# Kernel optimization log

Hardware: AMD Instinct MI355X
Metric: run time of the kernel (lower is better)

The kernel has to match this reference:

```python
import jax, jax.numpy as jnp
from jax import lax
import numpy as np

D_MODEL = 1024
BATCH = 8
SEQ = 4096
DEPTH = 4

HEAD_DIM = 64
N_HEADS_GROUP = 4
GROUP_WIDTH = N_HEADS_GROUP * HEAD_DIM
N_MIXERS = 4
D_MIX = N_MIXERS * GROUP_WIDTH
D_PLE = 256

RWKV_DECAY_RANK = 32
RWKV_ICL_RANK = 32
RWKV_GATE_RANK = 64
RWKV_GN_EPS = 64e-5
RWKV_WIDTHS = (GROUP_WIDTH, GROUP_WIDTH, GROUP_WIDTH, RWKV_DECAY_RANK, RWKV_ICL_RANK, RWKV_GATE_RANK)
D_IN_A = 3 * GROUP_WIDTH + RWKV_DECAY_RANK + RWKV_ICL_RANK + RWKV_GATE_RANK

GLA_KEY_DIM = 32
GLA_QK_WIDTH = N_HEADS_GROUP * GLA_KEY_DIM
GLA_GATE_RANK = 16
GLA_TAU = 16.0
GLA_CHUNK = 64
GLA_WIDTHS = (GLA_QK_WIDTH, GLA_QK_WIDTH, GROUP_WIDTH, GLA_GATE_RANK, GROUP_WIDTH)
D_IN_B = 2 * GLA_QK_WIDTH + 2 * GROUP_WIDTH + GLA_GATE_RANK

MLSTM_CONV = 4
MLSTM_CHUNK = 64
MLSTM_WIDTHS = (GROUP_WIDTH, GROUP_WIDTH, GROUP_WIDTH, GROUP_WIDTH, N_HEADS_GROUP, N_HEADS_GROUP)
D_IN_C = 4 * GROUP_WIDTH + 2 * N_HEADS_GROUP

MLA_Q_RANK = 256
MLA_KV_RANK = 128
MLA_NOPE = 64
MLA_ROPE = 32
MLA_V = HEAD_DIM
MLA_WIDTHS = (MLA_Q_RANK, MLA_KV_RANK, MLA_ROPE)
D_IN_D = MLA_Q_RANK + MLA_KV_RANK + MLA_ROPE
ROPE_THETA = 10000.0
ATTN_BLOCK = 128

D_IN = D_IN_A + D_IN_B + D_IN_C + D_IN_D

N_EXPERT_GROUPS = 4
EXPERTS_PER_GROUP = 8
N_EXPERTS = N_EXPERT_GROUPS * EXPERTS_PER_GROUP
TOP_K = 2
D_EXPERT = 512
MOE_BLOCK = 256

DN_ALPHA = (2.0 * DEPTH) ** 0.25
DN_BETA = (8.0 * DEPTH) ** -0.25
LN_EPS = 1e-5
NORM_EPS = 1e-6


def split_last(t, widths):
    return jnp.split(t, np.cumsum(widths)[:-1].tolist(), axis=-1)


def heads(t, d):
    return t.reshape(t.shape[:-1] + (t.shape[-1] // d, d))


def layer_norm(x, g, b, eps):
    xf = x.astype(jnp.float32)
    xc = xf - jnp.mean(xf, axis=-1, keepdims=True)
    y = xc * lax.rsqrt(jnp.mean(xc * xc, axis=-1, keepdims=True) + eps) * g
    if b is not None:
        y = y + b
    return y.astype(x.dtype)


def rms_norm(x, g, eps):
    xf = x.astype(jnp.float32)
    return (xf * lax.rsqrt(jnp.mean(xf * xf, axis=-1, keepdims=True) + eps) * g).astype(x.dtype)


def token_shift(x):
    return jnp.pad(x, ((0, 0), (1, 0), (0, 0)))[:, :-1]


def causal_depthwise_conv(x, w, b):
    width, ch = w.shape
    y = lax.conv_general_dilated(x, w[:, None, :].astype(x.dtype), window_strides=(1,),
                                 padding=((width - 1, 0),), dimension_numbers=('NWC', 'WIO', 'NWC'),
                                 feature_group_count=ch)
    return y + b


def rope_cos_sin(positions):
    inv_freq = ROPE_THETA ** (-jnp.arange(0, MLA_ROPE, 2, dtype=jnp.float32) / MLA_ROPE)
    ang = positions.astype(jnp.float32)[..., None] * inv_freq
    return jnp.cos(ang), jnp.sin(ang)


def apply_rope(x, cos, sin):
    x1, x2 = jnp.split(x, 2, axis=-1)
    return jnp.concatenate([x1 * cos - x2 * sin, x1 * sin + x2 * cos], axis=-1).astype(x.dtype)


def rwkv7_scan(r, w, k, v, a, b):
    bsz, _, nh, n = r.shape

    def step(state, inp):
        r_t, w_t, k_t, v_t, a_t, b_t = inp
        sa = jnp.einsum('bhvk,bhk->bhv', state, a_t)
        state = state * w_t[:, :, None, :] + sa[..., None] * b_t[:, :, None, :] + v_t[..., None] * k_t[:, :, None, :]
        return state, jnp.einsum('bhvk,bhk->bhv', state, r_t)

    seq = tuple(jnp.moveaxis(t, 1, 0) for t in (r, w, k, v, a, b))
    _, y = lax.scan(step, jnp.zeros((bsz, nh, n, n), jnp.float32), seq)
    return jnp.moveaxis(y, 0, 1)


def rwkv7_group(u, mu, w0, w_up, a0, a_up, g_up, k_k, k_a, r_k, gn_g, gn_b):
    bsz, s, _ = u.shape
    u = u + (token_shift(u) - u) * mu
    r, k, v, wd, ad, gd = split_last(u, RWKV_WIDTHS)
    log_neg_logw = -jax.nn.softplus(-(w0 + jnp.tanh(wd) @ w_up)) - 0.5
    decay = jnp.exp(-jnp.exp(log_neg_logw.astype(jnp.float32)))
    a = jax.nn.sigmoid(a0 + ad @ a_up)
    g = jax.nn.sigmoid(gd) @ g_up
    kk = heads(k * k_k, HEAD_DIM).astype(jnp.float32)
    kk = kk / jnp.maximum(jnp.sqrt(jnp.sum(kk * kk, axis=-1, keepdims=True)), 1e-12)
    k = k * (1.0 + (a - 1.0) * k_a)
    rh, kh, vh, ah = (heads(t, HEAD_DIM).astype(jnp.float32) for t in (r, k, v, a))
    y = rwkv7_scan(rh, heads(decay, HEAD_DIM), kh, vh, -kk, kk * ah)
    y = layer_norm(y, gn_g.reshape(N_HEADS_GROUP, HEAD_DIM), gn_b.reshape(N_HEADS_GROUP, HEAD_DIM), RWKV_GN_EPS)
    y = y + jnp.sum(rh * kh * r_k, axis=-1, keepdims=True) * vh
    return (y.reshape(bsz, s, GROUP_WIDTH) * g).astype(u.dtype)


def gla_chunked(q, k, v, log_a):
    bsz, s, nh, dk = q.shape
    dv = v.shape[-1]
    n = s // GLA_CHUNK

    def chunks(t):
        return jnp.moveaxis(t.astype(jnp.float32).reshape(bsz, n, GLA_CHUNK, nh, t.shape[-1]), 1, 0)

    causal = jnp.tril(jnp.ones((GLA_CHUNK, GLA_CHUNK), dtype=bool))[None, :, :, None, None]

    def step(state, inp):
        qc, kc, vc, lac = inp
        b = jnp.cumsum(lac, axis=1)
        rel = jnp.exp(jnp.where(causal, b[:, :, None] - b[:, None, :], -jnp.inf))
        scores = jnp.einsum('bihd,bjhd,bijhd->bhij', qc, kc, rel)
        o = jnp.einsum('bhij,bjhv->bihv', scores, vc) + jnp.einsum('bihd,bhdv->bihv', qc * jnp.exp(b), state)
        b_end = b[:, -1]
        state = state * jnp.exp(b_end)[..., None] + jnp.einsum('bjhd,bjhv->bhdv', kc * jnp.exp(b_end[:, None] - b), vc)
        return state, o

    _, o = lax.scan(step, jnp.zeros((bsz, nh, dk, dv), jnp.float32), (chunks(q), chunks(k), chunks(v), chunks(log_a)))
    return jnp.moveaxis(o, 0, 1).reshape(bsz, s, nh, dv)


def gla_group(u, alpha_up, alpha_b, norm_g):
    bsz, s, _ = u.shape
    q, k, v, ad, gate = split_last(u, GLA_WIDTHS)
    log_a = jax.nn.log_sigmoid((ad @ alpha_up + alpha_b).astype(jnp.float32)) / GLA_TAU
    o = gla_chunked(heads(q, GLA_KEY_DIM) * GLA_KEY_DIM ** -0.5, heads(k, GLA_KEY_DIM),
                    heads(v, HEAD_DIM), heads(log_a, GLA_KEY_DIM))
    o = rms_norm(o, norm_g.reshape(N_HEADS_GROUP, HEAD_DIM), NORM_EPS)
    return (o.reshape(bsz, s, GROUP_WIDTH) * jax.nn.silu(gate)).astype(u.dtype)


def mlstm_chunked(q, k, v, log_i, log_f):
    bsz, s, nh, d = q.shape
    c = MLSTM_CHUNK
    n = s // c

    def chunks(t):
        return jnp.moveaxis(t.reshape((bsz, n, c) + t.shape[2:]), 1, 0)

    causal = jnp.tril(jnp.ones((c, c), dtype=bool))

    def step(carry, inp):
        mem, nrm, m = carry
        qc, kc, vc, li, lf = inp
        li = jnp.swapaxes(li, 1, 2)
        f_cum = jnp.cumsum(jnp.swapaxes(lf, 1, 2), axis=-1)
        log_w = jnp.where(causal, f_cum[..., :, None] - f_cum[..., None, :] + li[..., None, :], -jnp.inf)
        log_carry = f_cum + m[..., None]
        m_row = jnp.maximum(jnp.max(log_w, axis=-1), log_carry)
        sc = jnp.einsum('bihd,bjhd->bhij', qc, kc) * jnp.exp(log_w - m_row[..., None])
        w_c = jnp.exp(log_carry - m_row)
        num = jnp.einsum('bhij,bjhd->bhid', sc, vc) + w_c[..., None] * jnp.einsum('bihd,bhde->bhie', qc, mem)
        den = jnp.sum(sc, axis=-1) + w_c * jnp.einsum('bihd,bhd->bhi', qc, nrm)
        h = num / jnp.maximum(jnp.abs(den), jnp.exp(-m_row))[..., None]
        f_end = f_cum[..., -1]
        log_kv = f_end[..., None] - f_cum + li
        m_new = jnp.maximum(f_end + m, jnp.max(log_kv, axis=-1))
        kw = jnp.exp(log_kv - m_new[..., None])
        carry_decay = jnp.exp(f_end + m - m_new)
        mem = carry_decay[..., None, None] * mem + jnp.einsum('bhj,bjhd,bjhe->bhde', kw, kc, vc)
        nrm = carry_decay[..., None] * nrm + jnp.einsum('bhj,bjhd->bhd', kw, kc)
        return (mem, nrm, m_new), jnp.swapaxes(h, 1, 2)

    init = (jnp.zeros((bsz, nh, d, d), jnp.float32), jnp.zeros((bsz, nh, d), jnp.float32),
            jnp.zeros((bsz, nh), jnp.float32))
    _, h = lax.scan(step, init, tuple(chunks(t) for t in (q, k, v, log_i, log_f)))
    return jnp.moveaxis(h, 0, 1).reshape(bsz, s, nh, d)


def mlstm_group(u, conv_w, conv_b, i_b, f_b, norm_g):
    bsz, s, _ = u.shape
    q, k, v, o, ig, fg = split_last(u, MLSTM_WIDTHS)
    qk = jax.nn.silu(causal_depthwise_conv(jnp.concatenate([q, k], axis=-1), conv_w, conv_b))
    q, k = jnp.split(qk, 2, axis=-1)
    log_i = (ig + i_b).astype(jnp.float32)
    log_f = jax.nn.log_sigmoid((fg + f_b).astype(jnp.float32))
    h = mlstm_chunked(heads(q, HEAD_DIM).astype(jnp.float32),
                      heads(k, HEAD_DIM).astype(jnp.float32) * HEAD_DIM ** -0.5,
                      heads(v, HEAD_DIM).astype(jnp.float32), log_i, log_f)
    h = layer_norm(h, norm_g.reshape(N_HEADS_GROUP, HEAD_DIM), None, LN_EPS)
    return (h.reshape(bsz, s, GROUP_WIDTH) * jax.nn.sigmoid(o)).astype(u.dtype)


def mla_group(u, cos, sin, q_norm_g, w_uq, kv_norm_g, w_ukv):
    bsz, s, _ = u.shape
    cq, ckv, kr = split_last(u, MLA_WIDTHS)
    q = heads(rms_norm(cq, q_norm_g, NORM_EPS) @ w_uq, MLA_NOPE + MLA_ROPE)
    kv = heads(rms_norm(ckv, kv_norm_g, NORM_EPS) @ w_ukv, MLA_NOPE + MLA_V)
    q_nope, q_rope = jnp.split(q, [MLA_NOPE], axis=-1)
    k_nope, v = jnp.split(kv, [MLA_NOPE], axis=-1)
# ... rest of the reference not shown
```

## Files before the change

### kernel.hip

```cpp
#ifndef CPU_TEST
#include <hip/hip_runtime.h>
#include <cstdio>
#include <cstdint>
#define HD __device__ __forceinline__
#define HDM __device__ __forceinline__
#define LANES 64
#else
#include <cmath>
#include <cstdio>
#include <cstdint>
#include <cstring>
#include <algorithm>
#define HD static inline
#define HDM inline
#define LANES 1
#endif

#define ONE_LAUNCH 1
#ifndef CFG_SMALL
constexpr int BATCH = 8, SEQ = 4096, DM = 1024, DEPTH = 4, DPLE = 256, DEXP = 512;
#else
constexpr int BATCH = 2, SEQ = 256, DM = 128, DEPTH = 2, DPLE = 32, DEXP = 128;
#endif
constexpr int T = BATCH * SEQ;
// ... 17 lines not shown
typedef unsigned short bf16_t;
HD float bf2f(bf16_t h) { unsigned u = (unsigned)h << 16; return __builtin_bit_cast(float, u); }
HD bf16_t f2bf(float f) { unsigned u = __builtin_bit_cast(unsigned, f); return (bf16_t)((u + 0x7fffu + ((u >> 16) & 1u)) >> 16); }
#ifndef CPU_TEST
HD unsigned pk2(float lo, float hi) { typedef float f2_t __attribute__((ext_vector_type(2))); typedef __bf16 b2_t __attribute__((ext_vector_type(2)));
    f2_t v = {lo, hi}; b2_t b = __builtin_convertvector(v, b2_t); return __builtin_bit_cast(unsigned, b); }
#else
HD unsigned pk2(float lo, float hi) { return (unsigned)f2bf(lo) | ((unsigned)f2bf(hi) << 16); }
#endif
typedef float f4v __attribute__((vector_size(16)));
typedef unsigned u4v __attribute__((vector_size(16)));
HD void ld8bf(const bf16_t* p, float* o) { const u4v w = *(const u4v*)p;
    for (int j = 0; j < 4; ++j) { o[2 * j] = __builtin_bit_cast(float, w[j] << 16); o[2 * j + 1] = __builtin_bit_cast(float, w[j] & 0xffff0000u); } }
HD void st8bf(bf16_t* p, const float* a) { u4v w; for (int j = 0; j < 4; ++j) w[j] = pk2(a[2 * j], a[2 * j + 1]); *(u4v*)p = w; }

constexpr size_t MiB = (size_t)1 << 20;
constexpr size_t al256(size_t x) { return (x + 255) & ~(size_t)255; }
constexpr size_t WS_CTL = 0, CTL_BYTES = 1 * MiB;
constexpr size_t WS_WIN = WS_CTL + CTL_BYTES;
constexpr size_t WS_WOUT = WS_WIN + al256((size_t)DINP * DM * 2);
constexpr size_t WS_WPG = WS_WOUT + al256((size_t)DM * DMIX * 2);
constexpr size_t WS_WP = WS_WPG + al256((size_t)DM * DM * 2);
constexpr size_t WS_WGU = WS_WP + al256((size_t)DM * DPLE * 2);
constexpr size_t WS_WD = WS_WGU + al256((size_t)NEXP * 2 * DEXP * DM * 2);
constexpr size_t WS_X = WS_WD + al256((size_t)NEXP * DM * DEXP * 2);
constexpr size_t WS_XB = WS_X + al256((size_t)T * DM * 4);
constexpr size_t WS_U = WS_XB + al256((size_t)T * DM * 2);
constexpr size_t WS_MIX = WS_U + al256((size_t)T * DINP * 2);
constexpr size_t WS_PB = WS_MIX + al256((size_t)T * DMIX * 2);
constexpr size_t WS_WUQ = WS_PB + al256((size_t)T * DPLE * 2);
constexpr size_t WS_WUKV = WS_WUQ + al256((size_t)512 * 256 * 2);
constexpr size_t WS_ROPE = WS_WUKV + al256((size_t)512 * 256 * 2);
constexpr size_t WS_RSTD = WS_ROPE + al256((size_t)T * 32 * 4);
constexpr size_t WS_SCR = WS_RSTD + al256((size_t)T * 2 * 4);
constexpr size_t TV = al256((size_t)T * GW * 4);
constexpr size_t WS_RW_R = WS_SCR, WS_RW_W = WS_RW_R + TV, WS_RW_K = WS_RW_W + TV, WS_RW_V = WS_RW_K + TV, WS_RW_A = WS_RW_V + TV,
                 WS_RW_B = WS_RW_A + TV, WS_RW_G = WS_RW_B + TV;
constexpr size_t WS_RW_PL = WS_RW_R, WS_RW_RY = WS_RW_R + (size_t)16 * MiB;
constexpr size_t WS_RW_QG = WS_RW_W, WS_RW_Y0 = WS_RW_K, WS_RW_GC = WS_RW_V;
static_assert(TV >= (size_t)32 * MiB || T < 32768, "chunk buffers alias the f32 field region");
constexpr size_t WS_YA = WS_RW_G + TV, WS_YB = WS_YA + TV, WS_YC = WS_YB + TV;
constexpr size_t WS_DEN = WS_YC + TV;
constexpr size_t WS_QK = WS_DEN + al256((size_t)T * 4 * 4);
constexpr size_t WS_GA = WS_QK + al256((size_t)T * 512 * 4);
constexpr size_t WS_LG = WS_GA + al256((size_t)T * 128 * 4);
constexpr size_t WS_AQ = WS_LG + al256((size_t)T * 8 * 4);
constexpr size_t WS_AK = WS_AQ + al256((size_t)T * 384 * 2);
constexpr size_t WS_AV = WS_AK + al256((size_t)T * 384 * 2);
constexpr size_t WS_RW_GG = WS_AV + al256((size_t)T * 256 * 2);
constexpr size_t WS_RW_VS = WS_RW_GG + al256((size_t)T * 256 * 2);
constexpr size_t WS_RW_BON = WS_RW_VS + al256((size_t)T * 256 * 2);
constexpr size_t WS_GLA_BLOB = WS_QK;
constexpr size_t WS_ML_BLOB = WS_RW_A;
constexpr size_t WS_MIXER_END = WS_RW_BON + al256((size_t)T * 4 * 4);
constexpr size_t WS_XG = WS_SCR;
constexpr size_t WS_H = WS_XG + al256((size_t)MAXROWS * DM * 2);
constexpr size_t WS_YBUF = WS_H + al256((size_t)MAXROWS * DEXP * 2);
constexpr size_t WS_PP = WS_YBUF + al256((size_t)2 * T * DM * 2);
constexpr size_t WS_TOKINFO = WS_PP + al256((size_t)T * DM * 2);
constexpr size_t WS_LIST = WS_TOKINFO + al256((size_t)T * 16);
constexpr size_t WS_ROWINFO = WS_LIST + al256((size_t)NEXP * T * 4);
constexpr size_t WS_ROWGATE = WS_ROWINFO + al256((size_t)MAXROWS * 4);
constexpr size_t WS_MOE_END = WS_ROWGATE + al256((size_t)MAXROWS * 4);
constexpr size_t WS_END = WS_MIXER_END > WS_MOE_END ? WS_MIXER_END : WS_MOE_END;
constexpr int CW_BAR = 4096;
constexpr int CW_ATT = 8192;
constexpr int CW_CNT = 16384;

struct Ctx {
    const void* in[N_IN];
    float* out;
    unsigned char* ws;
};
#ifndef CPU_TEST
typedef const __attribute__((address_space(4))) Ctx& CtxRef;
#else
typedef CtxRef CtxRef;
#endif
#define INF(i) ((const float*)C.in[i])
#define WSP(T_, off) ((T_*)(C.ws + (off)))

#ifndef CPU_TEST
HD float dpp_f(float v, int sel) { const int x = __builtin_bit_cast(int, v); int y;
    if (sel == 0) y = __builtin_amdgcn_update_dpp(0, x, 0xB1, 0xF, 0xF, true);
    else if (sel == 1) y = __builtin_amdgcn_update_dpp(0, x, 0x4E, 0xF, 0xF, true);
    else if (sel == 2) y = __builtin_amdgcn_update_dpp(0, x, 0x141, 0xF, 0xF, true);
    else y = __builtin_amdgcn_update_dpp(0, x, 0x140, 0xF, 0xF, true);
    return __builtin_bit_cast(float, y); }
HD float wave_sum(float v) {
    v += dpp_f(v, 0); v += dpp_f(v, 1); v += dpp_f(v, 2); v += dpp_f(v, 3);
    const int x = __builtin_bit_cast(int, v);
    return (__builtin_bit_cast(float, __builtin_amdgcn_readlane(x, 0)) + __builtin_bit_cast(float, __builtin_amdgcn_readlane(x, 16))) +
           (__builtin_bit_cast(float, __builtin_amdgcn_readlane(x, 32)) + __builtin_bit_cast(float, __builtin_amdgcn_readlane(x, 48))); }
HD float wave_max(float v) {
    v = fmaxf(v, dpp_f(v, 0)); v = fmaxf(v, dpp_f(v, 1)); v = fmaxf(v, dpp_f(v, 2)); v = fmaxf(v, dpp_f(v, 3));
    const int x = __builtin_bit_cast(int, v);
    return fmaxf(fmaxf(__builtin_bit_cast(float, __builtin_amdgcn_readlane(x, 0)), __builtin_bit_cast(float, __builtin_amdgcn_readlane(x, 16))),
                 fmaxf(__builtin_bit_cast(float, __builtin_amdgcn_readlane(x, 32)), __builtin_bit_cast(float, __builtin_amdgcn_readlane(x, 48)))); }
HD unsigned atom_add(unsigned* p, unsigned v) { return atomicAdd(p, v); }
#define WSYNC() __builtin_amdgcn_wave_barrier(); asm volatile("s_waitcnt lgkmcnt(0)" ::: "memory")
typedef __attribute__((address_space(3))) float* wsh_t;
#else
HD float wave_sum(float v) { return v; }
HD float wave_max(float v) { return v; }
HD unsigned atom_add(unsigned* p, unsigned v) { unsigned o = *p; *p += v; return o; }
#define WSYNC()
typedef float* wsh_t;
#endif
HD float sigmoidf_(float x) { return 1.f / (1.f + expf(-x)); }
#ifndef CPU_TEST
HD float softplusf_(float x) { return x > 15.f ? x : __logf(1.f + __expf(x)); }
#else
HD float softplusf_(float x) { return x > 20.f ? x : (x < -20.f ? expf(x) : log1pf(expf(x))); }
#endif
HD float siluf_(float x) { return x * sigmoidf_(x); }

HD int rowmap(int mode, int n) { return mode == 0 ? n : (mode == 1 ? (n >> 7) * 256 + (n & 127) : (n >> 7) * 256 + 128 + (n & 127)); }
HD void transpose_item(const float* W, int K, int N, int ldw, bf16_t* WT, int ldk, int mode, int item, int lane, wsh_t scr) {
    const int nblk = (N + 31) / 32, kb = item / nblk, nb = item % nblk, k0 = 64 * kb, n0 = 32 * nb;
    for (int idx = lane; idx < 2048; idx += LANES) { const int kk = idx >> 5, nn = idx & 31; const int n = n0 + nn;
        scr[kk * 33 + nn] = (n < N) ? W[(size_t)(k0 + kk) * ldw + n] : 0.f; }
    WSYNC();
    for (int idx = lane; idx < 256; idx += LANES) { const int n = idx >> 3, c = idx & 7;
        unsigned o[4];
        for (int j = 0; j < 4; ++j) o[j] = pk2(scr[(8 * c + 2 * j) * 33 + n], scr[(8 * c + 2 * j + 1) * 33 + n]);
        unsigned* dst = (unsigned*)(WT + (size_t)rowmap(mode, n0 + n) * ldk + k0 + 8 * c);
        dst[0] = o[0]; dst[1] = o[1]; dst[2] = o[2]; dst[3] = o[3]; }
    WSYNC();
}
HD void stage_convert(CtxRef C, int l, int gw, int ngw, int lane, wsh_t scr) {
    constexpr int NB_IN = DINP / 32;
    constexpr int I_IN = (DM / 64) * NB_IN, I_OUT = (DMIX / 64) * (DM / 32), I_PG = (DM / 64) * (DM / 32), I_PW = (DPLE / 64 > 0 ? DPLE / 64 : 1) * (DM / 32);
    constexpr int I_G1 = (DM / 64) * (DEXP / 32), I_D1 = (DEXP / 64) * (DM / 32);
    constexpr int NIT = I_IN + I_OUT + I_PG + I_PW + NEXP * (2 * I_G1 + I_D1);
    static_assert(DPLE % 32 == 0 && DEXP % 64 == 0, "shapes");
    for (int it = gw; it < NIT; it += ngw) {
        int r = it;
        if (r < I_IN) {
            const int nblk = NB_IN, kb = r / nblk, nb = r % nblk, k0 = 64 * kb, n0 = 32 * nb;
            const float* W = INF(I_WIN) + (size_t)l * DM * DIN; bf16_t* WT = WSP(bf16_t, WS_WIN);
            for (int idx = lane; idx < 2048; idx += LANES) { const int kk = idx >> 5, nn = idx & 31; const int n = n0 + nn;
                scr[kk * 33 + nn] = (n < DIN) ? W[(size_t)(k0 + kk) * DIN + n] : 0.f; }
            WSYNC();
            for (int idx = lane; idx < 256; idx += LANES) { const int n = idx >> 3, c = idx & 7; unsigned o[4];
                for (int j = 0; j < 4; ++j) o[j] = pk2(scr[(8 * c + 2 * j) * 33 + n], scr[(8 * c + 2 * j + 1) * 33 + n]);
                unsigned* dst = (unsigned*)(WT + (size_t)(n0 + n) * DM + k0 + 8 * c); dst[0] = o[0]; dst[1] = o[1]; dst[2] = o[2]; dst[3] = o[3]; }
            WSYNC();
            continue; }
        r -= I_IN;
        if (r < I_OUT) { transpose_item(INF(I_WOUT) + (size_t)l * DMIX * DM, DMIX, DM, DM, WSP(bf16_t, WS_WOUT), DMIX, 0, r, lane, scr); continue; } r -= I_OUT;
        if (r < I_PG) { transpose_item(INF(I_PLEG) + (size_t)l * DM * DM, DM, DM, DM, WSP(bf16_t, WS_WPG), DM, 0, r, lane, scr); continue; } r -= I_PG;
        if (r < I_PW) {
            if (DPLE >= 64) transpose_item(INF(I_PLEW) + (size_t)l * DPLE * DM, DPLE, DM, DM, WSP(bf16_t, WS_WP), DPLE, 0, r, lane, scr);
            continue; } r -= I_PW;
        const int e = r / (2 * I_G1 + I_D1); r -= e * (2 * I_G1 + I_D1);
        if (r < I_G1) { transpose_item(INF(I_WG) + ((size_t)l * NEXP + e) * DM * DEXP, DM, DEXP, DEXP, WSP(bf16_t, WS_WGU) + (size_t)e * 2 * DEXP * DM, DM, 1, r, lane, scr); continue; } r -= I_G1;
        if (r < I_G1) { transpose_item(INF(I_WU) + ((size_t)l * NEXP + e) * DM * DEXP, DM, DEXP, DEXP, WSP(bf16_t, WS_WGU) + (size_t)e * 2 * DEXP * DM, DM, 2, r, lane, scr); continue; } r -= I_G1;
        transpose_item(INF(I_WD) + ((size_t)l * NEXP + e) * DEXP * DM, DEXP, DM, DM, WSP(bf16_t, WS_WD) + (size_t)e * DM * DEXP, DEXP, 0, r, lane, scr);
    }
    {   const float* wq = INF(I_WUQ) + (size_t)l * 256 * 384; const float* gq = INF(I_QNG) + l * 256; bf16_t* o = WSP(bf16_t, WS_WUQ);
        for (int i = gw * LANES + lane; i < 512 * 256; i += ngw * LANES) { const int n = i >> 8, k = i & 255; o[i] = f2bf(n < 384 ? gq[k] * wq[(size_t)k * 384 + n] : 0.f); }
        const float* wk = INF(I_WUKV) + (size_t)l * 128 * 512; const float* gk = INF(I_KVNG) + l * 128; bf16_t* o2 = WSP(bf16_t, WS_WUKV);
        for (int i = gw * LANES + lane; i < 512 * 256; i += ngw * LANES) { const int n = i >> 8, k = i & 255; o2[i] = f2bf(k < 128 ? gk[k] * wk[(size_t)k * 512 + n] : 0.f); } }
    if (l == 0) {
        const int* pos = (const int*)C.in[I_POS]; float* rt = WSP(float, WS_ROPE);
        for (int i = gw * LANES + lane; i < T * 16; i += ngw * LANES) { const int t = i >> 4, f = i & 15; const float ang = (float)pos[t] * powf(10000.f, -(float)f / 16.f);
            rt[(size_t)t * 32 + f] = cosf(ang); rt[(size_t)t * 32 + 16 + f] = sinf(ang); } }
    {   const float* p = INF(I_P) + (size_t)l * T * DPLE; bf16_t* pb = WSP(bf16_t, WS_PB);
        const size_t n4 = (size_t)T * DPLE / 4;
        for (size_t i = (size_t)gw * LANES + lane; i < n4; i += (size_t)ngw * LANES) {
            const float* s = p + 4 * i; unsigned* d = (unsigned*)(pb + 4 * i); d[0] = pk2(s[0], s[1]); d[1] = pk2(s[2], s[3]); } }
    if (l == 0) { const float* x = INF(I_X); bf16_t* xb = WSP(bf16_t, WS_XB);
        const size_t n4 = (size_t)T * DM / 4;
        for (size_t i = (size_t)gw * LANES + lane; i < n4; i += (size_t)ngw * LANES) {
            const float* s = x + 4 * i; unsigned* d = (unsigned*)(xb + 4 * i); d[0] = pk2(s[0], s[1]); d[1] = pk2(s[2], s[3]); } }
#ifdef CFG_SMALL
    if (DPLE < 64) {
        const float* W = INF(I_PLEW) + (size_t)l * DPLE * DM; bf16_t* WT = WSP(bf16_t, WS_WP);
        for (int i = gw * LANES + lane; i < DPLE * DM; i += ngw * LANES) { const int k = i / DM, n = i % DM; WT[(size_t)n * DPLE + k] = f2bf(W[i]); } }
#endif
}

HD float ubf(const bf16_t* u, int t, int c) { return bf2f(u[(size_t)t * DINP + c]); }
HD void stage_prep(CtxRef C, int l, int gw, int ngw, int lane, wsh_t sh) {
    const bf16_t* u = WSP(bf16_t, WS_U);
    const float* mu = INF(I_MU) + l * DINA; const float* w0 = INF(I_W0) + l * GW; const float* wup = INF(I_WUP) + l * 32 * GW;
    const float* a0 = INF(I_A0) + l * GW; const float* aup = INF(I_AUP) + l * 32 * GW; const float* gup = INF(I_GUP) + l * 64 * GW;
    const float* kkw = INF(I_KK) + l * GW; const float* kaw = INF(I_KA) + l * GW;
    const float* glaup = INF(I_GLA_UP) + l * 16 * 128; const float* glab = INF(I_GLA_B) + l * 128;
    const float* convw = INF(I_CONVW) + l * 4 * 512; const float* convb = INF(I_CONVB) + l * 512;
    const float* ib = INF(I_IB) + l * 4; const float* fb = INF(I_FB) + l * 4;
    const float* qng = INF(I_QNG) + l * 256; const float* wuq = INF(I_WUQ) + (size_t)l * 256 * 384;
    const float* kvng = INF(I_KVNG) + l * 128; const float* wukv = INF(I_WUKV) + (size_t)l * 128 * 512;
    const int* pos = (const int*)C.in[I_POS];
    float* oR = WSP(float, WS_RW_R); float* oW = WSP(float, WS_RW_W); float* oK = WSP(float, WS_RW_K); float* oV = WSP(float, WS_RW_V);
    float* oA = WSP(float, WS_RW_A); float* oB = WSP(float, WS_RW_B); float* oG = WSP(float, WS_RW_G);
// ... 927 lines not shown

#define GLA_FETCH(c) do { const size_t t_ = tb + (size_t)(c) * 64 + lane; const bf16_t* ur = u + t_ * DINP; \
        pa0 = *(const u32x4*)(ur + UB_AD); pa1 = *(const u32x4*)(ur + UB_AD + 8); pq = *(const u32x2*)(ur + UB_Q + h * 32 + 4 * w); pk = *(const u32x2*)(ur + UB_K + h * 32 + 4 * w); \
        pv = *(const u32x4*)(u + (tb + (size_t)(c) * 64 + vtok) * DINP + UB_V + h * 64 + vpart * 8); } while (0)
#define GLA_PREP(buf) do { ATT_LAS unsigned char* B_ = lds + (buf) * L::BUF; \
        float adv[16]; _Pragma("unroll") for (int j = 0; j < 4; ++j) { adv[2 * j] = bfl(pa0[j]); adv[2 * j + 1] = bfh(pa0[j]); adv[8 + 2 * j] = bfl(pa1[j]); adv[9 + 2 * j] = bfh(pa1[j]); } \
        const float qv[4] = {bfl(pq[0]), bfh(pq[0]), bfl(pq[1]), bfh(pq[1])}, kv[4] = {bfl(pk[0]), bfh(pk[0]), bfl(pk[1]), bfh(pk[1])}; \
        float qo[4], ko[4]; \
        _Pragma("unroll") for (int d = 0; d < 4; ++d) { float z = ab[d]; _Pragma("unroll") for (int j = 0; j < 16; ++j) z += adv[j] * aup[j * 128 + d]; \
            const float la = -softplusf_(-z) * (1.f / 16.f); const float bc = scan64(la, lane); const float be = __builtin_bit_cast(float, __builtin_amdgcn_readlane(__builtin_bit_cast(int, bc), 63)); \
            qo[d] = qv[d] * __expf(bc) * 0.17677669529663687f; ko[d] = kv[d] * __expf(-bc); const float kh = kv[d] * __expf(be - bc); \
            ((ATT_LAS unsigned short*)(B_ + L::OFF_KH))[(4 * w + d) * PT + lane] = f2bf(kh); \
            if (lane == 63) ((ATT_LAS float*)(B_ + L::OFF_DEC))[4 * w + d] = __expf(be); } \
        *(ATT_LAS u32x2*)(B_ + L::OFF_Q + (lane * L::PQ + 4 * w) * 2) = (u32x2){cvtpk(qo[0], qo[1]), cvtpk(qo[2], qo[3])}; \
        *(ATT_LAS u32x2*)(B_ + L::OFF_K + (lane * L::PQ + 4 * w) * 2) = (u32x2){cvtpk(ko[0], ko[1]), cvtpk(ko[2], ko[3])}; \
        vt_write(B_, L::OFF_VT, vtok, vpart, pv); } while (0)
#define ML_FETCH(c) do { const int s_ = (c) * 64 + lane; const bf16_t* ur = u + (tb + s_) * DINP; \
        _Pragma("unroll") for (int j = 0; j < 4; ++j) { const bool ok = s_ - 3 + j >= 0; const bf16_t* up = ur + (ptrdiff_t)(j - 3) * DINP; \
            xq[j] = ok ? *(const u32x4*)(up + UC_Q + h * 64 + 8 * w) : (u32x4){0u, 0u, 0u, 0u}; xk[j] = ok ? *(const u32x4*)(up + UC_K + h * 64 + 8 * w) : (u32x4){0u, 0u, 0u, 0u}; } \
        pg = *(const u32x4*)(ur + UC_IG); pv = *(const u32x4*)(u + (tb + (size_t)(c) * 64 + vtok) * DINP + UC_V + h * 64 + vpart * 8); } while (0)
#define ML_PREP(buf) do { ATT_LAS unsigned char* B_ = lds + (buf) * L::BUF; \
        const unsigned gi_ = pg[h >> 1], gf_ = pg[2 + (h >> 1)]; const float ig = ((h & 1) ? bfh(gi_) : bfl(gi_)) + ibias; const float lf = -softplusf_(-(((h & 1) ? bfh(gf_) : bfl(gf_)) + fbias)); \
        const float F = scan64(lf, lane); const float Fe = __builtin_bit_cast(float, __builtin_amdgcn_readlane(__builtin_bit_cast(int, F), 63)); const float eF = __expf(F), wk = __expf(ig - F) * 0.125f, wkh = __expf(Fe - F + ig) * 0.125f; \
        float qo[8], ko[8]; \
        _Pragma("unroll") for (int ch = 0; ch < 8; ++ch) { float yq = cb[ch], yk = cb[256 + ch]; \
            _Pragma("unroll") for (int j = 0; j < 4; ++j) { const unsigned wq_ = xq[j][ch >> 1], wk_ = xk[j][ch >> 1]; \
                yq += cw[j * 512 + ch] * ((ch & 1) ? bfh(wq_) : bfl(wq_)); yk += cw[j * 512 + 256 + ch] * ((ch & 1) ? bfh(wk_) : bfl(wk_)); } \
            const float sq = siluf_(yq), sk = siluf_(yk); qo[ch] = sq * eF; ko[ch] = sk * wk; \
            ((ATT_LAS unsigned short*)(B_ + L::OFF_KH))[(8 * w + ch) * PT + lane] = f2bf(sk * wkh); } \
        *(ATT_LAS u32x4*)(B_ + L::OFF_Q + (lane * L::PQ + 8 * w) * 2) = (u32x4){cvtpk(qo[0], qo[1]), cvtpk(qo[2], qo[3]), cvtpk(qo[4], qo[5]), cvtpk(qo[6], qo[7])}; \
        *(ATT_LAS u32x4*)(B_ + L::OFF_K + (lane * L::PQ + 8 * w) * 2) = (u32x4){cvtpk(ko[0], ko[1]), cvtpk(ko[2], ko[3]), cvtpk(ko[4], ko[5]), cvtpk(ko[6], ko[7])}; \
        if (w == 0) ((ATT_LAS float*)(B_ + L::OFF_DEC))[lane] = __expf(Fe); \
        vt_write(B_, L::OFF_VT, vtok, vpart, pv); } while (0)
template <int MIX> __device__ __forceinline__ void stage1_units(ATT_LAS unsigned char* lds, CtxRef C, int l, int first, int stride) {
    typedef Lay<(MIX == 0 ? 32 : 64), (MIX == 0 ? 64 : 96)> L;
    int tid = threadIdx.x; asm volatile("" : "+v"(tid));
    const int lane = tid & 63, w = __builtin_amdgcn_readfirstlane(tid >> 6);
    const bf16_t* u = WSP(bf16_t, WS_U);
    const int vtok = tid >> 3, vpart = tid & 7;
    unsigned char* blobs = C.ws + (MIX == 0 ? WS_GLA_BLOB : WS_ML_BLOB);
    if (MIX == 1) { for (int i = tid; i < 32 * PT; i += 512) ((ATT_LAS unsigned short*)(lds + L::OFF_VT))[64 * PT + i] = (i < PT) ? (unsigned short)0x3f80 : (unsigned short)0; }
    constexpr int NC = SEQ / 64, NV = L::BUF / 16;
    for (int uu = first; uu < BATCH * NH * NC; uu += stride) {
        const int bh = uu / NC, c = uu % NC, h = bh & 3; const size_t tb = (size_t)(bh >> 2) * SEQ;
        if (MIX == 0) { const float* aup = INF(I_GLA_UP) + l * 16 * 128 + h * 32 + 4 * w; const float* ab = INF(I_GLA_B) + l * 128 + h * 32 + 4 * w;
            u32x4 pa0, pa1, pv; u32x2 pq, pk; GLA_FETCH(c); GLA_PREP(0); }
        else { const float* cw = INF(I_CONVW) + l * 4 * 512 + h * 64 + 8 * w; const float* cb = INF(I_CONVB) + l * 512 + h * 64 + 8 * w; const float ibias = INF(I_IB)[l * 4 + h], fbias = INF(I_FB)[l * 4 + h];
            u32x4 xq[4], xk[4], pg, pv; ML_FETCH(c); ML_PREP(0); }
        BAR_LDS();
        u32x4* dst = (u32x4*)(blobs + (size_t)uu * L::BUF);
        for (int i = tid; i < NV; i += 512) dst[i] = *(ATT_LAS const u32x4*)(lds + i * 16);
        BAR_LDS();
    }
}
template <int MIX> __device__ __forceinline__ void stage2_run(ATT_LAS unsigned char* lds, CtxRef C, int b, int h) {
    typedef Lay<(MIX == 0 ? 32 : 64), (MIX == 0 ? 64 : 96)> L;
    constexpr int DK = (MIX == 0 ? 32 : 64), NDV = (MIX == 0 ? 64 : 96), NCW = (MIX == 0 ? 4 : 6);
    int tid = threadIdx.x; asm volatile("" : "+v"(tid));
    const int lane = tid & 63, w = __builtin_amdgcn_readfirstlane(tid >> 6), r32 = lane & 31, hi = lane >> 5;
    constexpr int NC = SEQ / 64, NV = L::BUF / 16, NI = (NV + 511) / 512;
    const unsigned char* blobs = C.ws + (MIX == 0 ? WS_GLA_BLOB : WS_ML_BLOB) + (size_t)(b * 4 + h) * NC * L::BUF;
    float* Y = WSP(float, (MIX == 0 ? WS_YB : WS_YC)); float* DEN = WSP(float, WS_DEN);
    const size_t tb = (size_t)b * SEQ;
    f32x16 H[DK / 32], O;
#pragma unroll
    for (int d = 0; d < DK / 32; ++d)
#pragma unroll
        for (int r = 0; r < 16; ++r) H[d][r] = 0.f;
    const int ib = (MIX == 0) ? (w >> 1) : (w / 3), dvb = (MIX == 0) ? (w & 1) : (w % 3);
    u32x4 s0[NI], s1[NI];
#define LB_FETCH(S, c) do { const u32x4* src_ = (const u32x4*)(blobs + (size_t)(c) * L::BUF); _Pragma("unroll") for (int i = 0; i < NI; ++i) { const int ix = tid + 512 * i; if (ix < NV) S[i] = src_[ix]; } } while (0)
#define LB_WRITE(S, buf) do { _Pragma("unroll") for (int i = 0; i < NI; ++i) { const int ix = tid + 512 * i; if (ix < NV) *(ATT_LAS u32x4*)(lds + (buf) * L::BUF + ix * 16) = S[i]; } } while (0)
#define LB_STEP(c, SW) do { \
        if (w < NCW) { compute<DK, NDV>(lds + ((c) & 1) * L::BUF, ib, dvb, r32, hi, H, O); \
            const size_t t0 = tb + (size_t)(c) * 64 + 32 * ib; \
            if (MIX == 0 || dvb < 2) { float* yo = Y + t0 * GW + h * 64 + 32 * dvb + r32; _Pragma("unroll") for (int r = 0; r < 16; ++r) yo[(size_t)crow(r, hi) * GW] = O[r]; } \
            else if (r32 == 0) { _Pragma("unroll") for (int r = 0; r < 16; ++r) DEN[(t0 + crow(r, hi)) * 4 + h] = O[r]; } } \
        if ((c) + 1 < NC) { LB_WRITE(SW, ((c) + 1) & 1); if ((c) + 3 < NC) LB_FETCH(SW, (c) + 3); } \
        BAR_LDS(); } while (0)
    LB_FETCH(s0, 0); LB_FETCH(s1, 1); LB_WRITE(s0, 0); LB_FETCH(s0, 2);
    BAR_LDS();
    for (int c = 0; c < NC; c += 2) { LB_STEP(c, s1); LB_STEP(c + 1, s0); }
#undef LB_FETCH
#undef LB_WRITE
#undef LB_STEP
}
#undef GLA_FETCH
#undef GLA_PREP
#undef ML_FETCH
#undef ML_PREP
#undef MF32
}
#endif

#ifndef CPU_TEST
namespace rwk {
constexpr int NB = 16;
constexpr int VEC = 6 * 64;
constexpr int BUFB = NB * VEC * 4;
__device__ __forceinline__ float dpp_add(float v, int ctrl_sel) {
    int x = __builtin_bit_cast(int, v), y;
    if (ctrl_sel == 0) y = __builtin_amdgcn_update_dpp(0, x, 0xB1, 0xF, 0xF, true);
    else if (ctrl_sel == 1) y = __builtin_amdgcn_update_dpp(0, x, 0x4E, 0xF, 0xF, true);
    else if (ctrl_sel == 2) y = __builtin_amdgcn_update_dpp(0, x, 0x141, 0xF, 0xF, true);
    else y = __builtin_amdgcn_update_dpp(0, x, 0x140, 0xF, 0xF, true);
    return v + __builtin_bit_cast(float, y); }
__device__ __forceinline__ float red16(float v) { v = dpp_add(v, 0); v = dpp_add(v, 1); v = dpp_add(v, 2); v = dpp_add(v, 3); return v; }
__device__ __forceinline__ void run(ATT_LAS unsigned char* lds, CtxRef C, int b, int h, int rg) {
    int tid = threadIdx.x; asm volatile("" : "+v"(tid));
    const int lane = tid & 63, w = __builtin_amdgcn_readfirstlane(tid >> 6);
    const float* src[6] = {WSP(float, WS_RW_A), WSP(float, WS_RW_W), WSP(float, WS_RW_B), WSP(float, WS_RW_K), WSP(float, WS_RW_R), WSP(float, WS_RW_V)};
    float* Y = WSP(float, WS_YA);
    const size_t tb = (size_t)b * SEQ;
    const int lt = tid - 256;
#define RW_LOAD(batch, buf) do { _Pragma("unroll") for (int i = 0; i < 6; ++i) { const int p = lt + 256 * i; const int st = p / 96, vc = (p % 96) >> 4, pt = p & 15; \
        const float* sp = (vc == 0 ? src[0] : vc == 1 ? src[1] : vc == 2 ? src[2] : vc == 3 ? src[3] : vc == 4 ? src[4] : src[5]); \
        const f4v v4 = *(const f4v*)(sp + (tb + (size_t)(batch) * NB + st) * GW + h * 64 + pt * 4); \
        *(ATT_LAS f4v*)(lds + (buf) * BUFB + (st * VEC + vc * 64 + pt * 4) * 4) = v4; } } while (0)
    constexpr int NBATCH = SEQ / NB;
    if (w >= 4) RW_LOAD(0, 0);
    BAR_LDS();
    const int row = 16 * rg + 4 * w + (lane >> 4), cg = lane & 15;
    float S0 = 0.f, S1 = 0.f, S2 = 0.f, S3 = 0.f;
// ... 16 lines not shown
        }
        BAR_LDS();
    }
#undef RW_LOAD
}
}
#endif

#ifndef CPU_TEST
namespace rw7 {
using att::bf16x8; using att::f32x16; using att::u32x4; using att::u32x2; using att::cvtpk; using att::crow;
using lin::ldA16; using lin::ldP8; using lin::pack8; using lin::scan64; using lin::bfl; using lin::bfh;
#define MF32(a, b, c) __builtin_amdgcn_mfma_f32_32x32x16_bf16((a), (b), (c), 0, 0, 0)
constexpr int PA = 136, PZ = 68, PW = 40, PG_ = 72;
constexpr int X_WUP = 0, X_AUP = 5120, X_GUP = 10240, X_ACT = 19456;
constexpr int O_ZB = 71680, O_ZAB = 89088, O_RED = 106496;
constexpr int I_AT = 0, I_RT = 9216, I_BT = 18432, I_KT = 27648, I_ATT = 36864, I_BTT = 45568, I_KTT = 54272, I_VT = 62976;
constexpr int O_TIMG = O_ZAB, O_L21 = O_ZAB + 9216, O_T11T = O_ZAB + 11776, O_EX = 110592, O_GC = 126976;
static_assert(I_VT + 64 * 68 * 2 <= O_ZB && O_T11T + 2560 <= O_RED && O_RED + 4096 <= O_EX && O_EX + 16384 <= O_GC && O_GC + 256 <= 131072, "rw7 LDS map");
__device__ __forceinline__ void stage1_unit(ATT_LAS unsigned char* lds, CtxRef C, int l, int b, int h, int ch) {
    const int unit = (b * 4 + h) * (SEQ / 64) + ch;
    int tid = threadIdx.x; asm volatile("" : "+v"(tid));
    const int lane = tid & 63, w = __builtin_amdgcn_readfirstlane(tid >> 6), r32 = lane & 31, hi = lane >> 5;
    const bf16_t* u = WSP(bf16_t, WS_U); const float* mu = INF(I_MU) + l * DINA;
    const size_t t0 = (size_t)b * SEQ + (size_t)ch * 64;
    const bool seq0 = (ch == 0);
    const int atok = tid >> 3, apart = tid & 7;
    u32x4 lc0, lc1, lp0, lp1;
    { const bf16_t* p = u + (t0 + atok) * DINP + UA_WD + 16 * apart; lc0 = *(const u32x4*)p; lc1 = *(const u32x4*)(p + 8);
      if (seq0 && atok == 0) { lp0 = (u32x4){0u, 0u, 0u, 0u}; lp1 = lp0; } else { lp0 = *(const u32x4*)(p - DINP); lp1 = *(const u32x4*)(p - DINP + 8); } }
    u32x4 rc, kc, vc, rp, kp, vp;
    { const bf16_t* p = u + (t0 + lane) * DINP + h * 64 + 8 * w; rc = *(const u32x4*)(p + UA_R); kc = *(const u32x4*)(p + UA_K); vc = *(const u32x4*)(p + UA_V);
      if (seq0 && lane == 0) { rp = (u32x4){0u, 0u, 0u, 0u}; kp = rp; vp = rp; } else { rp = *(const u32x4*)(p - DINP + UA_R); kp = *(const u32x4*)(p - DINP + UA_K); vp = *(const u32x4*)(p - DINP + UA_V); } }
    { const float* wup = INF(I_WUP) + l * 32 * GW + h * 64; const float* aup = INF(I_AUP) + l * 32 * GW + h * 64; const float* gup = INF(I_GUP) + l * 64 * GW + h * 64;
      for (int i = tid; i < 2048; i += 512) { const int j = i >> 6, c = i & 63;
          ((ATT_LAS unsigned short*)(lds + X_WUP))[c * PW + j] = f2bf(wup[j * GW + c]); ((ATT_LAS unsigned short*)(lds + X_AUP))[c * PW + j] = f2bf(aup[j * GW + c]); }
      for (int i = tid; i < 4096; i += 512) { const int j = i >> 6, c = i & 63; ((ATT_LAS unsigned short*)(lds + X_GUP))[c * PG_ + j] = f2bf(gup[j * GW + c]); } }
    { float o[16];
#pragma unroll
      for (int j = 0; j < 4; ++j) { const float c0 = bfl(lc0[j]), c1 = bfh(lc0[j]), c2 = bfl(lc1[j]), c3 = bfh(lc1[j]); const float p0 = bfl(lp0[j]), p1 = bfh(lp0[j]), p2 = bfl(lp1[j]), p3 = bfh(lp1[j]);
          const float* m = mu + UA_WD + 16 * apart; o[2 * j] = c0 + (p0 - c0) * m[2 * j]; o[2 * j + 1] = c1 + (p1 - c1) * m[2 * j + 1]; o[8 + 2 * j] = c2 + (p2 - c2) * m[8 + 2 * j]; o[9 + 2 * j] = c3 + (p3 - c3) * m[9 + 2 * j]; }
      if (apart < 2) {
#pragma unroll
          for (int j = 0; j < 16; ++j) o[j] = tanhf(o[j]); }
      else if (apart >= 4) {
#pragma unroll
          for (int j = 0; j < 16; ++j) o[j] = sigmoidf_(o[j]); }
      ATT_LAS unsigned char* d = lds + X_ACT + (atok * PA + 16 * apart) * 2;
      *(ATT_LAS u32x4*)d = (u32x4){cvtpk(o[0], o[1]), cvtpk(o[2], o[3]), cvtpk(o[4], o[5]), cvtpk(o[6], o[7])};
      *(ATT_LAS u32x4*)(d + 16) = (u32x4){cvtpk(o[8], o[9]), cvtpk(o[10], o[11]), cvtpk(o[12], o[13]), cvtpk(o[14], o[15])}; }
    BAR_LDS();
    { const int tb = (w & 3) >> 1, cb = w & 1; f32x16 z0, z1;
#pragma unroll
      for (int r = 0; r < 16; ++r) { z0[r] = 0.f; z1[r] = 0.f; }
      ATT_LAS const unsigned char* arow = lds + X_ACT + ((32 * tb + r32) * PA + 8 * hi) * 2;
      if (w < 4) {
#pragma unroll
          for (int s = 0; s < 2; ++s) { z0 = MF32(ldA16(arow + 32 * s), ldA16(lds + X_WUP + ((32 * cb + r32) * PW + 16 * s + 8 * hi) * 2), z0);
              z1 = MF32(ldA16(arow + 64 + 32 * s), ldA16(lds + X_AUP + ((32 * cb + r32) * PW + 16 * s + 8 * hi) * 2), z1); }
          ATT_LAS float* zb = (ATT_LAS float*)(lds + O_ZB); ATT_LAS float* zab = (ATT_LAS float*)(lds + O_ZAB);
#pragma unroll
          for (int r = 0; r < 16; ++r) { zb[(32 * tb + crow(r, hi)) * PZ + 32 * cb + r32] = z0[r]; zab[(32 * tb + crow(r, hi)) * PZ + 32 * cb + r32] = z1[r]; }
      } else {
#pragma unroll
          for (int s = 0; s < 4; ++s) z0 = MF32(ldA16(arow + 128 + 32 * s), ldA16(lds + X_GUP + ((32 * cb + r32) * PG_ + 16 * s + 8 * hi) * 2), z0);
          bf16_t* gg = WSP(bf16_t, WS_RW_GG) + (t0 + 32 * tb) * GW + h * 64 + 32 * cb + r32;
#pragma unroll
          for (int r = 0; r < 16; ++r) gg[(size_t)crow(r, hi) * GW] = f2bf(z0[r]); } }
    BAR_LDS();
    {   const int cb8 = h * 64 + 8 * w;
        const float* w0 = INF(I_W0) + l * GW + cb8; const float* a0 = INF(I_A0) + l * GW + cb8; const float* kkw = INF(I_KK) + l * GW + cb8; const float* kaw = INF(I_KA) + l * GW + cb8;
        const float* rkw = INF(I_RK) + l * GW + cb8;
        ATT_LAS const float* zb = (ATT_LAS const float*)(lds + O_ZB) + lane * PZ + 8 * w; ATT_LAS const float* zab = (ATT_LAS const float*)(lds + O_ZAB) + lane * PZ + 8 * w;
        const f4v zA = *(ATT_LAS const f4v*)zb, zB = *(ATT_LAS const f4v*)(zb + 4), yA = *(ATT_LAS const f4v*)zab, yB = *(ATT_LAS const f4v*)(zab + 4);
        float rr[8], kk_[8], vv[8], lw[8], ai[8], kq[8]; float ss = 0.f, bon = 0.f;
#pragma unroll
        for (int i = 0; i < 8; ++i) {
// ... 451 lines not shown
```

Before: 7.837 ms.

## Pre-pack RWKV LoRA weights, prefetch next mixer unit, use fast sigmoid/tanh

The RWKV LoRA up-projection weights (w, a, g) are converted once per layer into a padded bf16 per-head blob in workspace. The RWKV stage-1 unit now copies that blob into LDS with vector loads instead of transposing and converting f32 weights in every unit. The GLA and mLSTM stage-1 loops now prefetch the next unit's inputs into registers before the current unit's barrier and store, so global load latency overlaps with work. Sigmoid and tanh switch to exp plus hardware reciprocal approximations, which adds some rounding error and costs extra registers and a little workspace.

```diff
diff --git a/kernel.hip b/kernel.hip
--- a/kernel.hip
+++ b/kernel.hip
@@ -73,7 +73,8 @@
 constexpr size_t WS_WUKV = WS_WUQ + al256((size_t)512 * 256 * 2);
 constexpr size_t WS_ROPE = WS_WUKV + al256((size_t)512 * 256 * 2);
 constexpr size_t WS_RSTD = WS_ROPE + al256((size_t)T * 32 * 4);
-constexpr size_t WS_SCR = WS_RSTD + al256((size_t)T * 2 * 4);
+constexpr size_t WS_RWW = WS_RSTD + al256((size_t)T * 2 * 4);
+constexpr size_t WS_SCR = WS_RWW + al256((size_t)4 * 19456);
 constexpr size_t TV = al256((size_t)T * GW * 4);
 constexpr size_t WS_RW_R = WS_SCR, WS_RW_W = WS_RW_R + TV, WS_RW_K = WS_RW_W + TV, WS_RW_V = WS_RW_K + TV, WS_RW_A = WS_RW_V + TV,
                  WS_RW_B = WS_RW_A + TV, WS_RW_G = WS_RW_B + TV;
@@ -116,7 +117,7 @@
 #ifndef CPU_TEST
 typedef const __attribute__((address_space(4))) Ctx& CtxRef;
 #else
-typedef CtxRef CtxRef;
+typedef const Ctx& CtxRef;
 #endif
 #define INF(i) ((const float*)C.in[i])
 #define WSP(T_, off) ((T_*)(C.ws + (off)))
@@ -148,7 +149,13 @@
 #define WSYNC()
 typedef float* wsh_t;
 #endif
+#ifndef CPU_TEST
+HD float sigmoidf_(float x) { return __builtin_amdgcn_rcpf(1.f + __expf(-x)); }
+HD float tanhf_(float x) { const float xc = fminf(fmaxf(x, -15.f), 15.f); return 1.f - 2.f * __builtin_amdgcn_rcpf(1.f + __expf(2.f * xc)); }
+#else
 HD float sigmoidf_(float x) { return 1.f / (1.f + expf(-x)); }
+HD float tanhf_(float x) { return tanhf(x); }
+#endif
 #ifndef CPU_TEST
 HD float softplusf_(float x) { return x > 15.f ? x : __logf(1.f + __expf(x)); }
 #else
@@ -203,6 +210,13 @@
         for (int i = gw * LANES + lane; i < 512 * 256; i += ngw * LANES) { const int n = i >> 8, k = i & 255; o[i] = f2bf(n < 384 ? gq[k] * wq[(size_t)k * 384 + n] : 0.f); }
         const float* wk = INF(I_WUKV) + (size_t)l * 128 * 512; const float* gk = INF(I_KVNG) + l * 128; bf16_t* o2 = WSP(bf16_t, WS_WUKV);
         for (int i = gw * LANES + lane; i < 512 * 256; i += ngw * LANES) { const int n = i >> 8, k = i & 255; o2[i] = f2bf(k < 128 ? gk[k] * wk[(size_t)k * 512 + n] : 0.f); } }
+    {
+        const float* wup = INF(I_WUP) + l * 32 * GW; const float* aup = INF(I_AUP) + l * 32 * GW; const float* gup = INF(I_GUP) + l * 64 * GW; bf16_t* o = WSP(bf16_t, WS_RWW);
+        for (int i = gw * LANES + lane; i < 4 * 9728; i += ngw * LANES) { const int h = i / 9728, r = i % 9728; float v = 0.f;
+            if (r < 2560) { const int c = r / 40, j = r % 40; if (j < 32) v = wup[j * GW + h * 64 + c]; }
+            else if (r < 5120) { const int c = (r - 2560) / 40, j = (r - 2560) % 40; if (j < 32) v = aup[j * GW + h * 64 + c]; }
+            else { const int c = (r - 5120) / 72, j = (r - 5120) % 72; if (j < 64) v = gup[j * GW + h * 64 + c]; }
+            o[i] = f2bf(v); } }
     if (l == 0) {
         const int* pos = (const int*)C.in[I_POS]; float* rt = WSP(float, WS_ROPE);
         for (int i = gw * LANES + lane; i < T * 16; i += ngw * LANES) { const int t = i >> 4, f = i & 15; const float ang = (float)pos[t] * powf(10000.f, -(float)f / 16.f);
@@ -1196,6 +1210,13 @@
         *(ATT_LAS u32x4*)(B_ + L::OFF_K + (lane * L::PQ + 8 * w) * 2) = (u32x4){cvtpk(ko[0], ko[1]), cvtpk(ko[2], ko[3]), cvtpk(ko[4], ko[5]), cvtpk(ko[6], ko[7])}; \
         if (w == 0) ((ATT_LAS float*)(B_ + L::OFF_DEC))[lane] = __expf(Fe); \
         vt_write(B_, L::OFF_VT, vtok, vpart, pv); } while (0)
+#define GLA_FETCHX(tb_, h_, c_) do { const size_t t_ = (tb_) + (size_t)(c_) * 64 + lane; const bf16_t* ur = u + t_ * DINP; \
+        pa0 = *(const u32x4*)(ur + UB_AD); pa1 = *(const u32x4*)(ur + UB_AD + 8); pq = *(const u32x2*)(ur + UB_Q + (h_) * 32 + 4 * w); pk = *(const u32x2*)(ur + UB_K + (h_) * 32 + 4 * w); \
+        pv = *(const u32x4*)(u + ((tb_) + (size_t)(c_) * 64 + vtok) * DINP + UB_V + (h_) * 64 + vpart * 8); } while (0)
+#define ML_FETCHX(tb_, h_, c_) do { const int s_ = (c_) * 64 + lane; const bf16_t* ur = u + ((tb_) + s_) * DINP; \
+        _Pragma("unroll") for (int j = 0; j < 4; ++j) { const bool ok = s_ - 3 + j >= 0; const bf16_t* up = ur + (ptrdiff_t)(j - 3) * DINP; \
+            xq[j] = ok ? *(const u32x4*)(up + UC_Q + (h_) * 64 + 8 * w) : (u32x4){0u, 0u, 0u, 0u}; xk[j] = ok ? *(const u32x4*)(up + UC_K + (h_) * 64 + 8 * w) : (u32x4){0u, 0u, 0u, 0u}; } \
+        pg = *(const u32x4*)(ur + UC_IG); pv = *(const u32x4*)(u + ((tb_) + (size_t)(c_) * 64 + vtok) * DINP + UC_V + (h_) * 64 + vpart * 8); } while (0)
 template <int MIX> __device__ __forceinline__ void stage1_units(ATT_LAS unsigned char* lds, CtxRef C, int l, int first, int stride) {
     typedef Lay<(MIX == 0 ? 32 : 64), (MIX == 0 ? 64 : 96)> L;
     int tid = threadIdx.x; asm volatile("" : "+v"(tid));
@@ -1204,13 +1225,16 @@
     const int vtok = tid >> 3, vpart = tid & 7;
     unsigned char* blobs = C.ws + (MIX == 0 ? WS_GLA_BLOB : WS_ML_BLOB);
     if (MIX == 1) { for (int i = tid; i < 32 * PT; i += 512) ((ATT_LAS unsigned short*)(lds + L::OFF_VT))[64 * PT + i] = (i < PT) ? (unsigned short)0x3f80 : (unsigned short)0; }
-    constexpr int NC = SEQ / 64, NV = L::BUF / 16;
-    for (int uu = first; uu < BATCH * NH * NC; uu += stride) {
-        const int bh = uu / NC, c = uu % NC, h = bh & 3; const size_t tb = (size_t)(bh >> 2) * SEQ;
-        if (MIX == 0) { const float* aup = INF(I_GLA_UP) + l * 16 * 128 + h * 32 + 4 * w; const float* ab = INF(I_GLA_B) + l * 128 + h * 32 + 4 * w;
-            u32x4 pa0, pa1, pv; u32x2 pq, pk; GLA_FETCH(c); GLA_PREP(0); }
-        else { const float* cw = INF(I_CONVW) + l * 4 * 512 + h * 64 + 8 * w; const float* cb = INF(I_CONVB) + l * 512 + h * 64 + 8 * w; const float ibias = INF(I_IB)[l * 4 + h], fbias = INF(I_FB)[l * 4 + h];
-            u32x4 xq[4], xk[4], pg, pv; ML_FETCH(c); ML_PREP(0); }
+    constexpr int NC = SEQ / 64, NV = L::BUF / 16, NU = BATCH * NH * NC;
+    u32x4 pa0, pa1, pv, pg, xq[4], xk[4]; u32x2 pq, pk;
+    if (first < NU) { const int bh = first / NC, c = first % NC; const size_t tb = (size_t)(bh >> 2) * SEQ;
+        if (MIX == 0) GLA_FETCHX(tb, bh & 3, c); else ML_FETCHX(tb, bh & 3, c); }
+    for (int uu = first; uu < NU; uu += stride) {
+        const int bh = uu / NC, h = bh & 3;
+        if (MIX == 0) { const float* aup = INF(I_GLA_UP) + l * 16 * 128 + h * 32 + 4 * w; const float* ab = INF(I_GLA_B) + l * 128 + h * 32 + 4 * w; GLA_PREP(0); }
+        else { const float* cw = INF(I_CONVW) + l * 4 * 512 + h * 64 + 8 * w; const float* cb = INF(I_CONVB) + l * 512 + h * 64 + 8 * w; const float ibias = INF(I_IB)[l * 4 + h], fbias = INF(I_FB)[l * 4 + h]; ML_PREP(0); }
+        { const int un = uu + stride; if (un < NU) { const int bhn = un / NC, cn = un % NC; const size_t tbn = (size_t)(bhn >> 2) * SEQ;
+            if (MIX == 0) GLA_FETCHX(tbn, bhn & 3, cn); else ML_FETCHX(tbn, bhn & 3, cn); } }
         BAR_LDS();
         u32x4* dst = (u32x4*)(blobs + (size_t)uu * L::BUF);
         for (int i = tid; i < NV; i += 512) dst[i] = *(ATT_LAS const u32x4*)(lds + i * 16);
@@ -1253,6 +1277,8 @@
 #undef GLA_PREP
 #undef ML_FETCH
 #undef ML_PREP
+#undef GLA_FETCHX
+#undef ML_FETCHX
 #undef MF32
 }
 #endif
@@ -1335,17 +1361,16 @@
     u32x4 rc, kc, vc, rp, kp, vp;
     { const bf16_t* p = u + (t0 + lane) * DINP + h * 64 + 8 * w; rc = *(const u32x4*)(p + UA_R); kc = *(const u32x4*)(p + UA_K); vc = *(const u32x4*)(p + UA_V);
       if (seq0 && lane == 0) { rp = (u32x4){0u, 0u, 0u, 0u}; kp = rp; vp = rp; } else { rp = *(const u32x4*)(p - DINP + UA_R); kp = *(const u32x4*)(p - DINP + UA_K); vp = *(const u32x4*)(p - DINP + UA_V); } }
-    { const float* wup = INF(I_WUP) + l * 32 * GW + h * 64; const float* aup = INF(I_AUP) + l * 32 * GW + h * 64; const float* gup = INF(I_GUP) + l * 64 * GW + h * 64;
-      for (int i = tid; i < 2048; i += 512) { const int j = i >> 6, c = i & 63;
-          ((ATT_LAS unsigned short*)(lds + X_WUP))[c * PW + j] = f2bf(wup[j * GW + c]); ((ATT_LAS unsigned short*)(lds + X_AUP))[c * PW + j] = f2bf(aup[j * GW + c]); }
-      for (int i = tid; i < 4096; i += 512) { const int j = i >> 6, c = i & 63; ((ATT_LAS unsigned short*)(lds + X_GUP))[c * PG_ + j] = f2bf(gup[j * GW + c]); } }
+    { const u32x4* wsrc = (const u32x4*)(C.ws + WS_RWW + (size_t)h * 19456);
+#pragma unroll
+      for (int i = 0; i < 3; ++i) { const int ix = tid + 512 * i; if (ix < 1216) *(ATT_LAS u32x4*)(lds + X_WUP + ix * 16) = wsrc[ix]; } }
     { float o[16];
 #pragma unroll
       for (int j = 0; j < 4; ++j) { const float c0 = bfl(lc0[j]), c1 = bfh(lc0[j]), c2 = bfl(lc1[j]), c3 = bfh(lc1[j]); const float p0 = bfl(lp0[j]), p1 = bfh(lp0[j]), p2 = bfl(lp1[j]), p3 = bfh(lp1[j]);
           const float* m = mu + UA_WD + 16 * apart; o[2 * j] = c0 + (p0 - c0) * m[2 * j]; o[2 * j + 1] = c1 + (p1 - c1) * m[2 * j + 1]; o[8 + 2 * j] = c2 + (p2 - c2) * m[8 + 2 * j]; o[9 + 2 * j] = c3 + (p3 - c3) * m[9 + 2 * j]; }
       if (apart < 2) {
 #pragma unroll
-          for (int j = 0; j < 16; ++j) o[j] = tanhf(o[j]); }
+          for (int j = 0; j < 16; ++j) o[j] = tanhf_(o[j]); }
       else if (apart >= 4) {
 #pragma unroll
           for (int j = 0; j < 16; ++j) o[j] = sigmoidf_(o[j]); }
```

Result: faster. 7.588 ms (-3.2%).
